# Performance work log

Measured on AMD Instinct MI355X. Metric: run time of the kernel, lower is better.

The kernel has to match this reference:

```python
import math
import jax, jax.numpy as jnp
from jax import lax
import numpy as np


D_MODEL = 2048
BATCH = 2
SEQ = 16384
DEPTH = 1

HEAD_DIM = 128
NSA_HEADS = 8
NSA_KV_GROUPS = 2
NSA_HPG = NSA_HEADS // NSA_KV_GROUPS
CMP_LEN = 32
CMP_STRIDE = 16
SEL_LEN = 64
SEL_TOPK = 16
WINDOW = 512
CMP_HIDDEN = 256
NSA_Q_BLOCK = 64
NSA_WIDTH = NSA_HEADS * HEAD_DIM
DIFF_HEADS = 4
DIFF_V_DIM = 2 * HEAD_DIM
DIFF_Q_BLOCK = 128
DIFF_WIDTH = DIFF_HEADS * DIFF_V_DIM
REL_BUCKETS = 32
REL_MAX_EXACT = 16
REL_MAX_DIST = 128
N_BIAS_HEADS = NSA_HEADS + DIFF_HEADS
D_FF = -(-8 * D_MODEL // (3 * 256)) * 256

EPS = 1e-6
NEG = -1e30
BIG = 1e30

SPLIT_SIZES = (
    NSA_HEADS * HEAD_DIM,
    NSA_KV_GROUPS * HEAD_DIM,
    NSA_KV_GROUPS * HEAD_DIM,
    NSA_KV_GROUPS * HEAD_DIM,
    NSA_KV_GROUPS * HEAD_DIM,
    NSA_KV_GROUPS * HEAD_DIM,
    NSA_KV_GROUPS * HEAD_DIM,
    NSA_HEADS * 3,
    DIFF_HEADS * 2 * HEAD_DIM,
    DIFF_HEADS * 2 * HEAD_DIM,
    DIFF_HEADS * DIFF_V_DIM,
    2 * D_MODEL,
)
D_IN_PROJ = int(sum(SPLIT_SIZES))
SPLIT_POINTS = tuple(int(v) for v in np.cumsum(SPLIT_SIZES)[:-1])


def rms_norm(x, g):
    xf = x.astype(jnp.float32)
    y = xf * lax.rsqrt(jnp.mean(xf * xf, axis=-1, keepdims=True) + EPS)
    return (y * g.astype(jnp.float32)).astype(x.dtype)


def masked_softmax(logits, mask):
    z = jnp.where(mask, logits, NEG)
    m = jnp.max(z, axis=-1, keepdims=True)
    e = jnp.where(mask, jnp.exp(z - m), 0.0)
    return e / jnp.maximum(jnp.sum(e, axis=-1, keepdims=True), 1e-30)


def t5_bucket(rel):
    n = jnp.maximum(rel, 0)
    nf = jnp.maximum(n, 1).astype(jnp.float32)
    large = REL_MAX_EXACT + (jnp.log(nf / REL_MAX_EXACT) / math.log(REL_MAX_DIST / REL_MAX_EXACT)
                             * (REL_BUCKETS - REL_MAX_EXACT)).astype(jnp.int32)
    large = jnp.minimum(large, REL_BUCKETS - 1)
    return jnp.where(n < REL_MAX_EXACT, n, large)


def compress_blocks(kv, pe, w1, w2):
    B, G, S, D = kv.shape
    halves = kv.reshape(B, G, S // CMP_STRIDE, CMP_STRIDE, D)
    nxt = jnp.pad(halves[:, :, 1:], ((0, 0), (0, 0), (0, 1), (0, 0), (0, 0)))
    blocks = jnp.concatenate([halves, nxt], axis=3) + pe
    hid = jax.nn.gelu(blocks.reshape(B, G, S // CMP_STRIDE, CMP_LEN * D) @ w1)
    return hid @ w2


def nsa_mixer(q, k_cmp, v_cmp, k_slc, v_slc, k_win, v_win, gates, table_nsa):
    B, G, P, S, D = q.shape
    scale = D ** -0.5
    n_cmp = S // CMP_STRIDE
    n_sel = S // SEL_LEN
    top_n = min(SEL_TOPK, n_sel)
    r_m = SEL_LEN // CMP_STRIDE
    r_n = CMP_LEN // CMP_STRIDE
    overlap = [sum(1 for m in range(r_m) for n in range(r_n) if m + n == s)
               for s in range(r_m + r_n - 1)]
    k_blk = k_slc.reshape(B, G, n_sel, SEL_LEN, D)
    v_blk = v_slc.reshape(B, G, n_sel, SEL_LEN, D)
    wpad = ((0, 0), (0, 0), (WINDOW, 0), (0, 0))
    k_wp = jnp.pad(k_win, wpad)
    v_wp = jnp.pad(v_win, wpad)
    c_end = jnp.arange(n_cmp, dtype=jnp.int32) * CMP_STRIDE + CMP_LEN - 1
    blk_ids = jnp.arange(n_sel, dtype=jnp.int32)
    sel_off = jnp.arange(SEL_LEN, dtype=jnp.int32)
    bi = jnp.arange(B)[:, None, None, None]
    gi = jnp.arange(G)[None, :, None, None]
    gi5 = gi[..., None]
    span = NSA_Q_BLOCK + WINDOW

    def block(i):
        t0 = i * NSA_Q_BLOCK
        tpos = t0 + jnp.arange(NSA_Q_BLOCK, dtype=jnp.int32)
        qb = lax.dynamic_slice_in_dim(q, t0, NSA_Q_BLOCK, axis=3)
        gb = lax.dynamic_slice_in_dim(gates, t0, NSA_Q_BLOCK, axis=3)
        rel_c = tpos[:, None] - c_end[None, :]
        bias_c = jnp.transpose(table_nsa[t5_bucket(rel_c)], (2, 3, 0, 1)).astype(jnp.float32)
        s_c = jnp.einsum('bgpqd,bgcd->bgpqc', qb, k_cmp).astype(jnp.float32) * scale + bias_c
        p_c = masked_softmax(s_c, rel_c >= 0)
        o_c = jnp.einsum('bgpqc,bgcd->bgpqd', p_c.astype(v_cmp.dtype), v_cmp)
        imp = jnp.pad(p_c.sum(axis=2), ((0, 0), (0, 0), (0, 0), (0, len(overlap) - 1)))
        p_slc = sum(w * imp[..., s: s + n_cmp: r_m] for s, w in enumerate(overlap))
        j_t = (tpos // SEL_LEN)[:, None]
        forced = (blk_ids == 0) | (blk_ids == j_t) | (blk_ids == j_t - 1)
        score = jnp.where(forced, BIG, jnp.where(blk_ids > j_t, NEG, p_slc))
        _, idx = lax.top_k(score, top_n)
        ks = k_blk[bi, gi, idx]
        vs = v_blk[bi, gi, idx]
        spos = idx[..., None] * SEL_LEN + sel_off
        rel_s = tpos[:, None, None] - spos
        bias_s = jnp.moveaxis(table_nsa[t5_bucket(rel_s), gi5], -1, 2).astype(jnp.float32)
        s_s = jnp.einsum('bgpqd,bgqnld->bgpqnl', qb, ks).astype(jnp.float32) * scale + bias_s
        m_sel = top_n * SEL_LEN
        p_s = masked_softmax(s_s.reshape(B, G, P, NSA_Q_BLOCK, m_sel),
                             (rel_s >= 0).reshape(B, G, 1, NSA_Q_BLOCK, m_sel))
        o_s = jnp.einsum('bgpqm,bgqmd->bgpqd', p_s.astype(vs.dtype),
                         vs.reshape(B, G, NSA_Q_BLOCK, m_sel, D))
        kwb = lax.dynamic_slice_in_dim(k_wp, t0, span, axis=2)
        vwb = lax.dynamic_slice_in_dim(v_wp, t0, span, axis=2)
        wpos = t0 - WINDOW + jnp.arange(span, dtype=jnp.int32)
        rel_w = tpos[:, None] - wpos[None, :]
        mask_w = (rel_w >= 0) & (rel_w < WINDOW) & (wpos[None, :] >= 0)
        bias_w = jnp.transpose(table_nsa[t5_bucket(rel_w)], (2, 3, 0, 1)).astype(jnp.float32)
        s_w = jnp.einsum('bgpqd,bgkd->bgpqk', qb, kwb).astype(jnp.float32) * scale + bias_w
        p_w = masked_softmax(s_w, mask_w)
        o_w = jnp.einsum('bgpqk,bgkd->bgpqd', p_w.astype(vwb.dtype), vwb)
        return gb[..., 0:1] * o_c + gb[..., 1:2] * o_s + gb[..., 2:3] * o_w

    out = lax.map(block, jnp.arange(S // NSA_Q_BLOCK, dtype=jnp.int32))
    return out.transpose(1, 0, 4, 2, 3, 5).reshape(B, S, G * P * D)


def diff_mixer(q1, q2, k1, k2, v, lam, table_diff):
    B, H, S, D = q1.shape
    scale = D ** -0.5
    kpos = jnp.arange(S, dtype=jnp.int32)

    def block(i):
        t0 = i * DIFF_Q_BLOCK
        tpos = t0 + jnp.arange(DIFF_Q_BLOCK, dtype=jnp.int32)
        rel = tpos[:, None] - kpos[None, :]
        mask = rel >= 0
        bias = jnp.transpose(table_diff[t5_bucket(rel)], (2, 0, 1)).astype(jnp.float32)
        q1b = lax.dynamic_slice_in_dim(q1, t0, DIFF_Q_BLOCK, axis=2)
        q2b = lax.dynamic_slice_in_dim(q2, t0, DIFF_Q_BLOCK, axis=2)
        a1 = masked_softmax(jnp.einsum('bhqd,bhkd->bhqk', q1b, k1).astype(jnp.float32) * scale + bias, mask)
        a2 = masked_softmax(jnp.einsum('bhqd,bhkd->bhqk', q2b, k2).astype(jnp.float32) * scale + bias, mask)
        a = a1 - lam * a2
        return jnp.einsum('bhqk,bhkd->bhqd', a.astype(v.dtype), v)

    out = lax.map(block, jnp.arange(S // DIFF_Q_BLOCK, dtype=jnp.int32))
    return out.transpose(1, 2, 0, 3, 4).reshape(B, H, S, v.shape[-1])


def setup_inputs(seed: int = 0) -> dict:
    key = jax.random.key(seed)
    ks = jax.random.split(key, 24)

    def nrm(k, shape, scale):
        return jax.random.normal(k, shape, jnp.float32) * scale

    kvin = CMP_LEN * HEAD_DIM
    return {
        'x': nrm(ks[0], (BATCH, SEQ, D_MODEL), 1.0),
        'norm_mix_g': 1.0 + nrm(ks[1], (DEPTH, D_MODEL), 0.02),
        'w_in': nrm(ks[2], (DEPTH, D_MODEL, D_IN_PROJ), D_MODEL ** -0.5),
        'cmp_pe_k': nrm(ks[3], (DEPTH, CMP_LEN, HEAD_DIM), 0.1),
        'cmp_pe_v': nrm(ks[4], (DEPTH, CMP_LEN, HEAD_DIM), 0.1),
        'cmp_w1_k': nrm(ks[5], (DEPTH, kvin, CMP_HIDDEN), kvin ** -0.5),
        'cmp_w2_k': nrm(ks[6], (DEPTH, CMP_HIDDEN, HEAD_DIM), CMP_HIDDEN ** -0.5),
        'cmp_w1_v': nrm(ks[7], (DEPTH, kvin, CMP_HIDDEN), kvin ** -0.5),
        'cmp_w2_v': nrm(ks[8], (DEPTH, CMP_HIDDEN, HEAD_DIM), CMP_HIDDEN ** -0.5),
        'diff_lq1': nrm(ks[9], (DEPTH, HEAD_DIM), 0.1),
        'diff_lk1': nrm(ks[10], (DEPTH, HEAD_DIM), 0.1),
        'diff_lq2': nrm(ks[11], (DEPTH, HEAD_DIM), 0.1),
        'diff_lk2': nrm(ks[12], (DEPTH, HEAD_DIM), 0.1),
        'diff_head_g': 1.0 + nrm(ks[13], (DEPTH, DIFF_HEADS, DIFF_V_DIM), 0.02),
        'w_up_nsa': nrm(ks[14], (DEPTH, NSA_WIDTH, D_MODEL), NSA_WIDTH ** -0.5),
        'w_up_diff': nrm(ks[15], (DEPTH, DIFF_WIDTH, D_MODEL), DIFF_WIDTH ** -0.5),
        'w_out': nrm(ks[16], (DEPTH, D_MODEL, D_MODEL), D_MODEL ** -0.5),
        'norm_ff_g': 1.0 + nrm(ks[17], (DEPTH, D_MODEL), 0.02),
        'w_ff_in': nrm(ks[18], (DEPTH, D_MODEL, 2 * D_FF), D_MODEL ** -0.5),
        'w_ff_out': nrm(ks[19], (DEPTH, D_FF, D_MODEL), D_FF ** -0.5),
        'rel_bias_table': nrm(ks[20], (REL_BUCKETS, N_BIAS_HEADS), 0.1),
        'norm_final_g': 1.0 + nrm(ks[21], (D_MODEL,), 0.02),
    }


def reference(x, norm_mix_g, w_in, cmp_pe_k, cmp_pe_v, cmp_w1_k, cmp_w2_k, cmp_w1_v, cmp_w2_v,
              diff_lq1, diff_lk1, diff_lq2, diff_lk2, diff_head_g, w_up_nsa, w_up_diff, w_out,
              norm_ff_g, w_ff_in, w_ff_out, rel_bias_table, norm_final_g):
    B, S, _ = x.shape
    G, P, HD = NSA_KV_GROUPS, NSA_HPG, HEAD_DIM
    table_nsa = rel_bias_table[:, :NSA_HEADS].reshape(REL_BUCKETS, G, P)
    table_diff = rel_bias_table[:, NSA_HEADS:]

    def groups(t, n):
        return t.reshape(B, S, n, -1).transpose(0, 2, 1, 3)

    for l in range(DEPTH):
        h = rms_norm(x, norm_mix_g[l])
        proj = h @ w_in[l]
        (q_n, kc, vc, ksl, vsl, kw, vw, g_n, q_d, k_d, v_d, g_m) = jnp.split(proj, SPLIT_POINTS, axis=-1)
        q_n = q_n.reshape(B, S, G, P, HD).transpose(0, 2, 3, 1, 4)
        k_cmp = compress_blocks(groups(kc, G), cmp_pe_k[l], cmp_w1_k[l], cmp_w2_k[l])
        v_cmp = compress_blocks(groups(vc, G), cmp_pe_v[l], cmp_w1_v[l], cmp_w2_v[l])
        nsa_gates = jax.nn.sigmoid(g_n.reshape(B, S, G, P, 3).transpose(0, 2, 3, 1, 4))
        o_nsa = nsa_mixer(q_n, k_cmp, v_cmp, groups(ksl, G), groups(vsl, G),
                          groups(kw, G), groups(vw, G), nsa_gates, table_nsa)
        q_d = q_d.reshape(B, S, DIFF_HEADS, 2, HD)
        k_d = k_d.reshape(B, S, DIFF_HEADS, 2, HD)
        q1 = q_d[:, :, :, 0].transpose(0, 2, 1, 3)
        q2 = q_d[:, :, :, 1].transpose(0, 2, 1, 3)
# ... rest of the reference not shown
```

## Files before the change

### kernel.hip

```cpp
#include <hip/hip_runtime.h>
#include <hip/hip_cooperative_groups.h>
#include <cstdio>
#include <cstdint>
namespace cg = cooperative_groups;

#ifndef MK_N_LAUNCHES
#define MK_N_LAUNCHES 1
#endif
#define CMP_IN_P4 1
#define DUP_MASK 0x0

#define LAS __attribute__((address_space(3)))
typedef unsigned short bf16_t;
typedef short bf16x8 __attribute__((ext_vector_type(8)));
typedef short s16x4 __attribute__((ext_vector_type(4)));
typedef float f32x4 __attribute__((ext_vector_type(4)));
typedef float f32x16 __attribute__((ext_vector_type(16)));
typedef unsigned u32x4 __attribute__((ext_vector_type(4)));
typedef unsigned u32x2 __attribute__((ext_vector_type(2)));

constexpr int SEQ = 16384, NBATCH = 2, TOK = NBATCH * SEQ, DM = 2048, DFF = 5632, HD = 128;
constexpr int NPROJ_SRC = 9752, NPROJ = 9984;
constexpr int KCROWS = SEQ + 16;
constexpr float SM_SCALE = 0.08838834764831845f;
// ... 42 lines not shown

__device__ __forceinline__ unsigned cvtpk(float lo, float hi) { unsigned r; asm volatile("v_cvt_pk_bf16_f32 %0, %1, %2" : "=v"(r) : "v"(lo), "v"(hi)); return r; }
__device__ __forceinline__ float bf2f(unsigned short h) { return __uint_as_float((unsigned)h << 16); }
__device__ __forceinline__ float sigmoidf_(float x) { return __builtin_amdgcn_rcpf(1.f + __builtin_amdgcn_exp2f(-1.4426950408889634f * x)); }
__device__ __forceinline__ int lane_id() {
    unsigned l; asm volatile("v_mbcnt_lo_u32_b32 %0, -1, 0\n\tv_mbcnt_hi_u32_b32 %0, -1, %0" : "=v"(l)); return (int)(l & 63u); }
__device__ __forceinline__ float xor1_(float v) { return __int_as_float(__builtin_amdgcn_update_dpp(0, __float_as_int(v), 0xB1, 0xf, 0xf, false)); }
#define DPP_F(v, ctrl) __int_as_float(__builtin_amdgcn_update_dpp(0, __float_as_int(v), ctrl, 0xf, 0xf, false))
__device__ __forceinline__ float row16_sum(float v) {
    v += DPP_F(v, 0xB1); v += DPP_F(v, 0x4E); v += DPP_F(v, 0x141); v += DPP_F(v, 0x140); return v; }
__device__ __forceinline__ float wave_sum(float v) {
    v = row16_sum(v);
    { auto rr = __builtin_amdgcn_permlane16_swap(__float_as_uint(v), __float_as_uint(v), false, false); v = __uint_as_float(rr[0]) + __uint_as_float(rr[1]); }
    { auto rr = __builtin_amdgcn_permlane32_swap(__float_as_uint(v), __float_as_uint(v), false, false); v = __uint_as_float(rr[0]) + __uint_as_float(rr[1]); }
    return v;
}

namespace pg8 {
constexpr int BM = 256, BK = 64, HALF = 128, HTB = HALF * BK * 2, STAGE_BYTES = 8 * HTB, NXCD = 8, WGM = 8;
__host__ __device__ __forceinline__ int lds_byte(int r, int c) { const int st = (r >> 4) * 2 + (c >> 5), rr = r & 15, cc = c & 31, ob = rr * 64 + cc * 2; return st * 1024 + (ob ^ (((ob >> 9) & 1) << 5)); }
__host__ __device__ __forceinline__ void stage_rc(int b, int& R, int& C) { const int st = b / 1024, sb = b % 1024, swz = sb ^ (((sb >> 9) & 1) << 5); R = (st >> 1) * 16 + swz / 64; C = (st & 1) * 32 + (swz % 64) / 2; }
__host__ __device__ __forceinline__ int perm32(int rho) { const int n = rho >> 4, i = rho & 15; return 8 * (i >> 2) + 4 * n + (i & 3); }
struct Unit { int pm, pn; };
struct Gemm { const bf16_t* A; const bf16_t* Bt; int M, N, K, lda, tps; size_t slab; };
struct StaticOrder {
    int nM, nN, nwg, G, c;
    __device__ void init(int M, int N, int G_, int c_) { nM = M / BM; nN = N / BM; nwg = nM * nN; G = G_; c = c_; }
    __device__ bool next(int i, Unit& u) const {
        const long L = (long)i * G + c; if (L >= nwg) return false;
        int wgid = (int)L; { const int q = nwg / NXCD, r = nwg % NXCD, xcd = wgid % NXCD, off = wgid / NXCD; wgid = (xcd < r ? xcd * (q + 1) : r * (q + 1) + (xcd - r) * q) + off; }
        const int nig = WGM * nN, gid = wgid / nig, fm = gid * WGM, gsz = (nM - fm) < WGM ? (nM - fm) : WGM;
        u.pm = fm + ((wgid % nig) % gsz); u.pn = (wgid % nig) / gsz; return true;
    }
    __device__ __forceinline__ bool first(Unit& u, int, LAS unsigned char*) { return next(0, u); }
    __device__ __forceinline__ bool advance(int ui, Unit& u, int, LAS unsigned char*) { return next(ui + 1, u); }
};
struct QueueOrder {
    int nM, nN, start, cnt; unsigned* ctr; unsigned id_nxt, pend;
    __device__ void init(int M, int N, int xq, unsigned* ctr_) { nM = M / BM; nN = N / BM; const int nwg = nM * nN, q = nwg / NXCD, r = nwg % NXCD;
        cnt = q + (xq < r ? 1 : 0); start = xq < r ? xq * (q + 1) : r * (q + 1) + (xq - r) * q; ctr = ctr_ + xq; id_nxt = 0u; pend = 0u; }
    __device__ __forceinline__ bool decode(unsigned off, Unit& u) const { if (off >= (unsigned)cnt) return false; const int wgid = start + (int)off;
        const int nig = WGM * nN, gid = wgid / nig, fm = gid * WGM, gsz = (nM - fm) < WGM ? (nM - fm) : WGM;
        u.pm = fm + ((wgid % nig) % gsz); u.pn = (wgid % nig) / gsz; return true; }
    __device__ __forceinline__ bool first(Unit& u, int tid, LAS unsigned char* lds) {
        volatile LAS unsigned* qw = (volatile LAS unsigned*)(lds + STAGE_BYTES + 64);
        if (tid == 0) { const unsigned a0 = atomicAdd(ctr, 1u), a1 = atomicAdd(ctr, 1u); qw[0] = a0; qw[1] = a1; }
        asm volatile("s_waitcnt vmcnt(0) lgkmcnt(0)" ::: "memory"); __builtin_amdgcn_s_barrier(); __builtin_amdgcn_s_barrier(); asm volatile("" ::: "memory");
        const unsigned i0 = (unsigned)__builtin_amdgcn_readfirstlane((int)qw[0]); id_nxt = (unsigned)__builtin_amdgcn_readfirstlane((int)qw[1]);
        asm volatile("s_waitcnt lgkmcnt(0)" ::: "memory"); __builtin_amdgcn_s_barrier(); asm volatile("" ::: "memory");
        if (tid == 0) pend = atomicAdd(ctr, 1u);
        return decode(i0, u);
    }
    __device__ __forceinline__ bool advance(int, Unit& u, int tid, LAS unsigned char* lds) {
        volatile LAS unsigned* qw = (volatile LAS unsigned*)(lds + STAGE_BYTES + 64);
        const bool ok = decode(id_nxt, u);
        if (tid == 0) qw[0] = pend;
        asm volatile("s_waitcnt lgkmcnt(0)" ::: "memory"); __builtin_amdgcn_s_barrier(); __builtin_amdgcn_s_barrier(); asm volatile("" ::: "memory");
        id_nxt = (unsigned)__builtin_amdgcn_readfirstlane((int)qw[0]); asm volatile("s_waitcnt lgkmcnt(0)" ::: "memory");
        if (tid == 0) pend = atomicAdd(ctr, 1u);
        return ok;
    }
};
template <class Epi, class Sched>
__device__ __forceinline__ void gemm_phase(LAS unsigned char* lds, const Gemm g, Sched& S, const Epi& E, const int wid) {
    const int lane = lane_id(), tid = wid * 64 + lane, wr = wid >> 2, wc = wid & 3, fr = lane & 15, fq = lane >> 4;
    const int K = g.K, nt = K / BK, lda = g.lda;
    unsigned voffA[2], voffB[2];
#pragma unroll
    for (int i = 0; i < 2; ++i) { int R, C; stage_rc(tid * 16 + i * 8192, R, C); const int Rb = (R & ~31) + perm32(R & 31);
        voffA[i] = (unsigned)(R * lda + C) * 2u; voffB[i] = (unsigned)(Rb * K + C) * 2u; }
    const size_t kstep = (size_t)(BK * 2);
    const size_t hstepA = (size_t)HALF * lda * 2, hstepB = (size_t)HALF * K * 2;
    const unsigned ldsw = (unsigned)wid * 1024u;
    const int aoff = lds_byte(wr * 64 + fr, fq * 8), boff = lds_byte(wc * 32 + fr, fq * 8);
#define PG8_TILEA(pm) ((const char*)g.A + ((size_t)((pm) / g.tps) * g.slab + (size_t)((pm) % g.tps) * 256 * lda) * 2)
#define PG8_TILEB(pn) ((const char*)g.Bt + (size_t)(pn) * 2 * hstepB)
#define PG8_SA(b, h) (((b) * 2 + (h)) * HTB)
#define PG8_SB(b, h) ((4 + (b) * 2 + (h)) * HTB)
#define PG8_STAGE(bufoff, gbase, voff) do { _Pragma("unroll") for (int _i = 0; _i < 2; ++_i) \
        __builtin_amdgcn_global_load_lds((const unsigned*)((const char*)(gbase) + (voff)[_i]), (LAS unsigned*)(lds + (bufoff) + ldsw + _i * 8192), 16, 0, 0); } while (0)
#define PG8_LDA(dst, b, h) do { _Pragma("unroll") for (int m = 0; m < 4; ++m) _Pragma("unroll") for (int k = 0; k < 2; ++k) dst[m][k] = *(const LAS bf16x8*)(lds + PG8_SA(b, h) + aoff + m * 2048 + k * 1024); } while (0)
#define PG8_LDB(dst, b, h) do { _Pragma("unroll") for (int n = 0; n < 2; ++n) _Pragma("unroll") for (int k = 0; k < 2; ++k) dst[n][k] = *(const LAS bf16x8*)(lds + PG8_SB(b, h) + boff + n * 2048 + k * 1024); } while (0)
#define PG8_MMA(ai, bj, At, Bt) do { __builtin_amdgcn_s_setprio(1); _Pragma("unroll") for (int m = 0; m < 4; ++m) _Pragma("unroll") for (int n = 0; n < 2; ++n) _Pragma("unroll") for (int k = 0; k < 2; ++k) \
        acc[ai][bj][m][n] = __builtin_amdgcn_mfma_f32_16x16x32_bf16(Bt[n][k], At[m][k], acc[ai][bj][m][n], 0, 0, 0); __builtin_amdgcn_s_setprio(0); } while (0)
#define PG8_WAIT_V(n) asm volatile("s_waitcnt vmcnt(" #n ")" ::: "memory")
#define PG8_WAIT_L(n) asm volatile("s_waitcnt lgkmcnt(" #n ")" ::: "memory")
#define PG8_BAR __builtin_amdgcn_s_barrier()
#define PG8_SCHED __builtin_amdgcn_sched_barrier(0)
    Unit cur, nxt; int ui = 0;
    if (!S.first(cur, tid, lds)) return;
    f32x4 acc[2][2][4][2];
#pragma unroll
    for (int a = 0; a < 2; ++a)
#pragma unroll
        for (int b = 0; b < 2; ++b)
#pragma unroll
            for (int m = 0; m < 4; ++m)
#pragma unroll
                for (int n = 0; n < 2; ++n) acc[a][b][m][n] = (f32x4){0.f, 0.f, 0.f, 0.f};
    bf16x8 At[4][2], B0[2][2], B1[2][2];
    const char* cA = PG8_TILEA(cur.pm); const char* cB = PG8_TILEB(cur.pn);
    PG8_STAGE(PG8_SB(0, 0), cB, voffB); PG8_STAGE(PG8_SB(0, 1), cB + hstepB, voffB); PG8_STAGE(PG8_SA(0, 0), cA, voffA); PG8_STAGE(PG8_SA(0, 1), cA + hstepA, voffA);
    if (wr == 1) PG8_BAR;
    PG8_WAIT_V(2); PG8_BAR;
    PG8_STAGE(PG8_SB(1, 0), cB + kstep, voffB); PG8_STAGE(PG8_SA(1, 0), cA + kstep, voffA); PG8_STAGE(PG8_SB(1, 1), cB + hstepB + kstep, voffB);
    PG8_WAIT_V(6); PG8_BAR;
    for (;;) {
        const bool has_next = S.advance(ui, nxt, tid, lds);
        const char* nA = has_next ? PG8_TILEA(nxt.pm) : cA; const char* nB = has_next ? PG8_TILEB(nxt.pn) : cB;
        for (int t = 0; t < nt; t += 2) {
            const bool last = (t == nt - 2);
            const char* a1 = cA + (size_t)(t + 1) * kstep;
            const char* a2 = last ? nA : cA + (size_t)(t + 2) * kstep; const char* b2 = last ? nB : cB + (size_t)(t + 2) * kstep;
            const char* a3 = a2 + kstep; const char* b3 = b2 + kstep;
            PG8_LDB(B0, 0, 0); PG8_LDB(B1, 0, 1); PG8_SCHED; PG8_LDA(At, 0, 0); PG8_STAGE(PG8_SA(1, 1), a1 + hstepA, voffA);
            PG8_WAIT_V(8); PG8_WAIT_L(0); PG8_BAR; PG8_MMA(0, 0, At, B0); PG8_MMA(0, 1, At, B1); PG8_BAR; PG8_SCHED;
            PG8_LDA(At, 0, 1); PG8_STAGE(PG8_SB(0, 0), b2, voffB); PG8_STAGE(PG8_SB(0, 1), b2 + hstepB, voffB); PG8_STAGE(PG8_SA(0, 0), a2, voffA);
            PG8_WAIT_V(8); PG8_WAIT_L(0); PG8_BAR; PG8_MMA(1, 0, At, B0); PG8_MMA(1, 1, At, B1); PG8_BAR; PG8_SCHED;
            PG8_LDB(B0, 1, 0); PG8_LDB(B1, 1, 1); PG8_SCHED; PG8_LDA(At, 1, 0); PG8_STAGE(PG8_SA(0, 1), a2 + hstepA, voffA);
            PG8_WAIT_V(8); PG8_WAIT_L(0); PG8_BAR; PG8_MMA(0, 0, At, B0); PG8_MMA(0, 1, At, B1); PG8_BAR; PG8_SCHED;
            PG8_LDA(At, 1, 1); PG8_STAGE(PG8_SB(1, 0), b3, voffB); PG8_STAGE(PG8_SB(1, 1), b3 + hstepB, voffB); PG8_STAGE(PG8_SA(1, 0), a3, voffA);
            PG8_WAIT_V(8); PG8_WAIT_L(0); PG8_BAR; PG8_MMA(1, 0, At, B0); PG8_MMA(1, 1, At, B1); PG8_BAR; PG8_SCHED;
        }
        if (wr == 0) PG8_BAR;
        E(acc, cur, wr, wc, fr, fq);
        if (!has_next) break;
#pragma unroll
        for (int a = 0; a < 2; ++a)
#pragma unroll
            for (int b = 0; b < 2; ++b)
#pragma unroll
                for (int m = 0; m < 4; ++m)
#pragma unroll
                    for (int n = 0; n < 2; ++n) acc[a][b][m][n] = (f32x4){0.f, 0.f, 0.f, 0.f};
        cur = nxt; cA = nA; cB = nB; ++ui;
        if (wr == 1) PG8_BAR;
    }
    PG8_WAIT_V(0);
    PG8_BAR;
#undef PG8_TILEA
#undef PG8_TILEB
// ... 201 lines not shown
      pmax = fmaxf(__uint_as_float(rr[0]), __uint_as_float(rr[1])); }
    constexpr float C2 = 1.4426950408889634f * SM_SCALE;
    if (__builtin_expect(__all((pmax - m_reg) * SM_SCALE <= THR), 1)) { mn = m_reg; alpha = 1.f; }
    else { mn = fmaxf(m_reg, pmax); alpha = __builtin_amdgcn_exp2f((m_reg - mn) * C2); m_reg = mn; }
    const float mnL = -mn * C2;
#pragma unroll
    for (int r = 0; r < 16; ++r) p0[r] = fmaf(p0[r], C2, mnL);
#pragma unroll
    for (int r = 0; r < 16; ++r) p1[r] = fmaf(p1[r], C2, mnL);
#pragma unroll
    for (int r = 0; r < 16; ++r) p0[r] = __builtin_amdgcn_exp2f(p0[r]);
}
#define PK4(P, B_, OUT) do { unsigned a0 = cvtpk(P[B_+0], P[B_+1]), a1 = cvtpk(P[B_+2], P[B_+3]);                          \
        unsigned b0 = cvtpk(P[B_+4], P[B_+5]), b1 = cvtpk(P[B_+6], P[B_+7]);                                             \
        auto r0 = __builtin_amdgcn_permlane32_swap(a0, b0, false, false); auto r1 = __builtin_amdgcn_permlane32_swap(a1, b1, false, false); \
        u32x4 w = {r0[0], r1[0], r0[1], r1[1]}; OUT = *reinterpret_cast<bf16x8*>(&w); } while (0)
__device__ __forceinline__ void finishSM(f32x16& p0, f32x16& p1, float alpha, float& l_reg, bf16x8& pa0, bf16x8& pa1, bf16x8& pa2, bf16x8& pa3) {
#pragma unroll
    for (int r = 0; r < 16; ++r) p1[r] = __builtin_amdgcn_exp2f(p1[r]);
    float ps = 0;
#pragma unroll
    for (int r = 0; r < 16; ++r) ps += p0[r];
#pragma unroll
    for (int r = 0; r < 16; ++r) ps += p1[r];
    { auto rr = __builtin_amdgcn_permlane32_swap(__float_as_uint(ps), __float_as_uint(ps), false, false);
      ps = __uint_as_float(rr[0]) + __uint_as_float(rr[1]); }
    l_reg = l_reg * alpha + ps;
    PK4(p0, 0, pa0); PK4(p0, 8, pa1); PK4(p1, 0, pa2); PK4(p1, 8, pa3);
}
template <int KB, bool SK>
__device__ __forceinline__ void qkt(f32x16& p0, f32x16& p1, const char* K_lds, int r32, int hi, const bf16x8* qr, bool act) {
    if (SK && !act) return;
    p0 = f32x16{}; p1 = f32x16{};
    const char* kb[4];
#pragma unroll
    for (int dd = 0; dd < 4; ++dd) kb[dd] = K_lds + KB * SHM_K + KSWZ(r32, (dd * 16 + hi * 8) * 2);
#pragma unroll
    for (int d0 = 0; d0 < 8; ++d0) { const char* a = kb[d0 & 3] + (d0 >> 2) * 128;
        bf16x8 b0 = *reinterpret_cast<const bf16x8*>(a);
        bf16x8 b1 = *reinterpret_cast<const bf16x8*>(a + 32 * 256);
        p0 = __builtin_amdgcn_mfma_f32_32x32x16_bf16(b0, qr[d0], p0, 0, 0, 0);
        p1 = __builtin_amdgcn_mfma_f32_32x32x16_bf16(b1, qr[d0], p1, 0, 0, 0); }
}
template <int VB, bool SK>
__device__ __forceinline__ void pv_tile(f32x16* o, int vb0, bf16x8 pa0, bf16x8 pa1, bf16x8 pa2, bf16x8 pa3, bool act) {
    if (SK && !act) return;
#define TRRD(dst, off) asm volatile("ds_read_b64_tr_b16 %0, %1 offset:%2" : "=&v"(dst) : "v"(vb0), "i"(off) : "memory")
#define PV_D0(d0) do { s16x4 l0, l1, l2, l3, h0, h1, h2, h3; constexpr int b_ = VB * SHM_V + v_rd_off(d0, 0, 0); \
        TRRD(l0, b_); TRRD(h0, b_ + 2048); TRRD(l1, b_ + 4096); TRRD(h1, b_ + 6144); TRRD(l2, b_ + 8192); TRRD(h2, b_ + 10240); TRRD(l3, b_ + 12288); TRRD(h3, b_ + 14336); \
        asm volatile("s_waitcnt lgkmcnt(0)" ::: "memory"); SBAR();   \
        o[d0] = __builtin_amdgcn_mfma_f32_32x32x16_bf16(pa0, (bf16x8){l0[0], l0[1], l0[2], l0[3], h0[0], h0[1], h0[2], h0[3]}, o[d0], 0, 0, 0);   \
        o[d0] = __builtin_amdgcn_mfma_f32_32x32x16_bf16(pa1, (bf16x8){l1[0], l1[1], l1[2], l1[3], h1[0], h1[1], h1[2], h1[3]}, o[d0], 0, 0, 0);   \
        o[d0] = __builtin_amdgcn_mfma_f32_32x32x16_bf16(pa2, (bf16x8){l2[0], l2[1], l2[2], l2[3], h2[0], h2[1], h2[2], h2[3]}, o[d0], 0, 0, 0);   \
        o[d0] = __builtin_amdgcn_mfma_f32_32x32x16_bf16(pa3, (bf16x8){l3[0], l3[1], l3[2], l3[3], h3[0], h3[1], h3[2], h3[3]}, o[d0], 0, 0, 0); } while (0)
    PV_D0(0); PV_D0(1); PV_D0(2); PV_D0(3);
#undef PV_D0
#undef TRRD
}

__device__ __forceinline__ void pv_tile2(f32x16* o, f32x16* o2, int vb0, bf16x8 pa0, bf16x8 pa1, bf16x8 pa2, bf16x8 pa3) {
#define TRRD(dst, off) asm volatile("ds_read_b64_tr_b16 %0, %1 offset:%2" : "=&v"(dst) : "v"(vb0), "i"(off) : "memory")
#define PV2_D0(d0) do { s16x4 l0, l1, l2, l3, h0, h1, h2, h3, L0, L1, L2, L3, H0, H1, H2, H3; constexpr int b_ = v_rd_off(d0, 0, 0), c_ = SHM_V + v_rd_off(d0, 0, 0); \
        TRRD(l0, b_); TRRD(h0, b_ + 2048); TRRD(L0, c_); TRRD(H0, c_ + 2048); TRRD(l1, b_ + 4096); TRRD(h1, b_ + 6144); TRRD(L1, c_ + 4096); TRRD(H1, c_ + 6144); \
        TRRD(l2, b_ + 8192); TRRD(h2, b_ + 10240); TRRD(L2, c_ + 8192); TRRD(H2, c_ + 10240); TRRD(l3, b_ + 12288); TRRD(h3, b_ + 14336); TRRD(L3, c_ + 12288); TRRD(H3, c_ + 14336); \
        asm volatile("s_waitcnt lgkmcnt(0)" ::: "memory"); SBAR();   \
        o[d0]  = __builtin_amdgcn_mfma_f32_32x32x16_bf16(pa0, (bf16x8){l0[0], l0[1], l0[2], l0[3], h0[0], h0[1], h0[2], h0[3]}, o[d0], 0, 0, 0);   \
        o2[d0] = __builtin_amdgcn_mfma_f32_32x32x16_bf16(pa0, (bf16x8){L0[0], L0[1], L0[2], L0[3], H0[0], H0[1], H0[2], H0[3]}, o2[d0], 0, 0, 0);  \
        o[d0]  = __builtin_amdgcn_mfma_f32_32x32x16_bf16(pa1, (bf16x8){l1[0], l1[1], l1[2], l1[3], h1[0], h1[1], h1[2], h1[3]}, o[d0], 0, 0, 0);   \
        o2[d0] = __builtin_amdgcn_mfma_f32_32x32x16_bf16(pa1, (bf16x8){L1[0], L1[1], L1[2], L1[3], H1[0], H1[1], H1[2], H1[3]}, o2[d0], 0, 0, 0);  \
        o[d0]  = __builtin_amdgcn_mfma_f32_32x32x16_bf16(pa2, (bf16x8){l2[0], l2[1], l2[2], l2[3], h2[0], h2[1], h2[2], h2[3]}, o[d0], 0, 0, 0);   \
        o2[d0] = __builtin_amdgcn_mfma_f32_32x32x16_bf16(pa2, (bf16x8){L2[0], L2[1], L2[2], L2[3], H2[0], H2[1], H2[2], H2[3]}, o2[d0], 0, 0, 0);  \
        o[d0]  = __builtin_amdgcn_mfma_f32_32x32x16_bf16(pa3, (bf16x8){l3[0], l3[1], l3[2], l3[3], h3[0], h3[1], h3[2], h3[3]}, o[d0], 0, 0, 0);   \
        o2[d0] = __builtin_amdgcn_mfma_f32_32x32x16_bf16(pa3, (bf16x8){L3[0], L3[1], L3[2], L3[3], H3[0], H3[1], H3[2], H3[3]}, o2[d0], 0, 0, 0); } while (0)
    PV2_D0(0); PV2_D0(1); PV2_D0(2); PV2_D0(3);
#undef PV2_D0
#undef TRRD
}

struct BlockRef { const bf16_t* Q; const bf16_t* K; const bf16_t* V; bf16_t* O; int P0; const float* tb; const unsigned* sel; const bf16_t* V2; bf16_t* O2; };
struct Seam { bf16x8 qr[8]; bf16x8 st_v0, st_v1, st_k0, st_k1; };
__device__ __forceinline__ int swa_jlo(int P0, int W) { const int lowk = P0 - W + 1; return lowk > 0 ? lowk / KVBLK : 0; }
#define ROW(p, k0, rr) ((const bf16_t*)((const char*)((p) + (size_t)((k0) + ((rr) - sr)) * D) + loff))
#define VMW() asm volatile("s_waitcnt vmcnt(0)" ::: "memory")
#define VMWN(n) asm volatile("s_waitcnt vmcnt(%0)" :: "i"(n) : "memory")
#define SLOAD_H(Kp, Vp, k0) do { S.st_v0 = load8(ROW(Vp, k0, sr)); S.st_v1 = load8(ROW(Vp, k0, 32 + sr));              \
                         S.st_k0 = load8(ROW(Kp, k0, sr)); S.st_k1 = load8(ROW(Kp, k0, 32 + sr)); } while (0)
#define SWRITE_HK(bf) do { *(bf16x8*)(K_lds + (bf) * SHM_K + kws) = S.st_k0; *(bf16x8*)(K_lds + (bf) * SHM_K + kws + 32 * 256) = S.st_k1; } while (0)
#define SWRITE_HV(bf) do { *(bf16x8*)(V_lds + (bf) * SHM_V + vst0) = S.st_v0; *(bf16x8*)(V_lds + (bf) * SHM_V + vst1) = S.st_v1; } while (0)
#define SWRITE_H(bf) do { SWRITE_HV(bf); SWRITE_HK(bf); } while (0)
template <int MODE> __device__ __forceinline__ int mode_w() { return MODE == 1 ? 512 : (1 << 30); }
template <int MODE> __device__ __forceinline__ size_t qrow_off(int wid, int r) { return MODE == 2 ? ((size_t)(r >> 3) * SEQ + wid * 8 + (r & 7)) * D : (size_t)(wid * QBLK + r) * D; }
__device__ __forceinline__ void sel_stage(const BlockRef& b, char* lds, int par, int wid) {
    const int tid = wid * 64 + lane_id();
    if (tid < 128) { const u32x4 w = *(const u32x4*)(b.sel + (size_t)(b.P0 + (tid >> 1)) * 8 + (tid & 1) * 4);
        *(u32x4*)(lds + LDS_SEL + par * 2048 + (tid >> 1) * 32 + (tid & 1) * 16) = w; }
}
template <int MODE>
__device__ __forceinline__ void attn_prime(const BlockRef& cur, char* lds, Seam& S, int par, const int wid) {
    const int W = mode_w<MODE>();
    const int lane = lane_id(), tid = wid * 64 + lane, r32 = lane & 31, hi = lane >> 5;
    const int sr = tid >> 4, sc = (tid & 15) * 8, kws = KSWZ(sr, sc * 2); char* K_lds = lds + 2 * SHM_V;
    const unsigned loff = (unsigned)(sr * D + sc) * 2u;
    const int kb0 = swa_jlo(cur.P0, W) * KVBLK;
#pragma unroll
    for (int d0 = 0; d0 < 8; ++d0) S.qr[d0] = load8(cur.Q + qrow_off<MODE>(wid, r32) + d0 * 16 + hi * 8);
    if (MODE == 2) sel_stage(cur, lds, par, wid);
    SLOAD_H(cur.K, cur.V, kb0); VMW(); SWRITE_HK(0);
// ... 501 lines not shown
#define SEAM(k) do { if (IN(k) && IN((k) + 1)) cg::this_grid().sync(); } while (0)
#ifndef DUP_MASK
#define DUP_MASK 0
#endif
#define REPS(k) for (int rep_ = 0; rep_ <= ((DUP_MASK >> (k)) & 1); ++rep_)
#define REPSYNC() do { if (rep_ == 0 && false) {} } while (0)
    const float* x = args.in[I_X];
    float* out = args.out;
    bf16_t* XN = (bf16_t*)(ws + WS_XN);

    REPS(0) if (IN(0)) {
        if (rep_) cg::this_grid().sync();
        LAS float* scr = (LAS float*)(ldsl + wave * 16384);
        constexpr int I0 = 32 * (NPROJ / 32), I1 = I0 + 32 * (2 * DFF / 32), I2 = I1 + (DFF / 64) * (DM / 32), I3 = I2 + 32 * (DM / 32), I4 = I3 + 16 * (DM / 32), I5 = I4 + 16 * (DM / 32),
                      I6 = I5 + 64 * 8, I7 = I6 + 64 * 8, I8 = I7 + 4 * 8, I9 = I8 + 4 * 8;
        for (int it = gw; it < I9; it += NGW) {
            if (it < I0)      transpose_item<1>(args.in[I_WIN], DM, NPROJ_SRC, (bf16_t*)(ws + WS_WIN), NPROJ / 32, scr, it, lane);
            else if (it < I1) transpose_item<2>(args.in[I_WFFI], DM, 2 * DFF, (bf16_t*)(ws + WS_WFFI), 2 * DFF / 32, scr, it - I0, lane);
            else if (it < I2) transpose_item<0>(args.in[I_WFFO], DFF, DM, (bf16_t*)(ws + WS_WFFO), DM / 32, scr, it - I1, lane);
            else if (it < I3) transpose_item<0>(args.in[I_WOUT], DM, DM, (bf16_t*)(ws + WS_WOUT), DM / 32, scr, it - I2, lane);
            else if (it < I4) transpose_item<0>(args.in[I_WUPN], 1024, DM, (bf16_t*)(ws + WS_WUPN), DM / 32, scr, it - I3, lane);
            else if (it < I5) transpose_item<0>(args.in[I_WUPD], 1024, DM, (bf16_t*)(ws + WS_WUPD), DM / 32, scr, it - I4, lane);
            else if (it < I6) transpose_item<0>(args.in[I_W1K], 4096, 256, (bf16_t*)(ws + WS_W1K), 8, scr, it - I5, lane);
            else if (it < I7) transpose_item<0>(args.in[I_W1V], 4096, 256, (bf16_t*)(ws + WS_W1V), 8, scr, it - I6, lane);
            else if (it < I8) transpose_item<3>(args.in[I_W2K], 256, 128, (bf16_t*)(ws + WS_W2K), 8, scr, it - I7, lane);
            else              transpose_item<3>(args.in[I_W2V], 256, 128, (bf16_t*)(ws + WS_W2V), 8, scr, it - I8, lane);
        }
        for (int m = gw; m < TOK; m += NGW) rms_row<true>(x + (size_t)m * DM, args.in[I_NMG], XN + (size_t)m * DM, lane);
        for (int o = gw; o < 512; o += NGW) {
            const int kv = o >> 8, n = o & 255; const float* pe = args.in[kv ? I_PEV : I_PEK]; const float* w1 = args.in[kv ? I_W1V : I_W1K];
            float s = 0.f; for (int k = lane; k < 4096; k += 64) s += pe[k] * w1[(size_t)k * 256 + n];
            s = wave_sum(s); if (lane == 0) ((float*)(ws + (kv ? WS_BV : WS_BK)))[n] = s;
        }
        if (bx == 0 && tid < 64) ((unsigned*)ws)[tid] = 0u;
        { const int gt = bx * 512 + tid;
          if (gt < 2048) { const int slab = gt >> 8, off = (gt & 255) * 8; bf16_t* p = (bf16_t*)(ws + (slab < 4 ? WS_KC : WS_VC)) + ((size_t)(slab & 3) * KCROWS + SEQ) * 128 + off;
              *(u32x4*)p = (u32x4){0u, 0u, 0u, 0u}; } }
    }
    SEAM(0);
#ifdef EXTRA_SYNCS
    for (int es = 0; es < EXTRA_SYNCS; ++es) cg::this_grid().sync();
#endif
    REPS(1) if (IN(1)) {
        if (rep_) cg::this_grid().sync();
        pg8::Gemm g{XN, (const bf16_t*)(ws + WS_WIN), TOK, NPROJ, DM, DM, TOK / 256, 0};
        pg8::QueueOrder S; S.init(TOK, NPROJ, bx & 7, (unsigned*)ws + 32);
        pg8::EpiProj E{ws};
        pg8::gemm_phase(ldsl, g, S, E, wave);
    }
    SEAM(1);
    REPS(2) if (IN(2) && !CMP_IN_P4) {
        if (rep_) cg::this_grid().sync();
        for (int kv = 0; kv < 2; ++kv) {
            pg8::Gemm g{(const bf16_t*)(ws + (kv ? WS_VC : WS_KC)), (const bf16_t*)(ws + (kv ? WS_W1V : WS_W1K)), 4096, 256, 4096, 2048, 4, (size_t)KCROWS * 128};
            pg8::StaticOrder S; S.init(4096, 256, G, (bx + 128 * kv) % G);
            pg8::EpiCmp1 E{(bf16_t*)(ws + (kv ? WS_HV : WS_HK)), (const float*)(ws + (kv ? WS_BV : WS_BK))};
            pg8::gemm_phase(ldsl, g, S, E, wave);
        }
    }
    if (!CMP_IN_P4) SEAM(2);
    REPS(3) if (IN(3) && !CMP_IN_P4) {
        if (rep_) cg::this_grid().sync();
        for (int kv = 0; kv < 2; ++kv) {
            pg8::Gemm g{(const bf16_t*)(ws + (kv ? WS_HV : WS_HK)), (const bf16_t*)(ws + (kv ? WS_W2V : WS_W2K)), 4096, 256, 256, 256, 16, 0};
            pg8::StaticOrder S; S.init(4096, 256, G, (bx + 128 * kv) % G);
            pg8::EpiCmp2 E{(bf16_t*)(ws + (kv ? WS_VCMP : WS_KCMP))};
            pg8::gemm_phase(ldsl, g, S, E, wave);
        }
    }
    if (!CMP_IN_P4) SEAM(3);
    REPS(4) if (IN(4)) {
        if (rep_) cg::this_grid().sync();
        if (CMP_IN_P4) {
            for (int u = bx; u < 32; u += G) {
                const int kv = u >> 4, pm = u & 15;
                {
                    const bf16_t* A = (const bf16_t*)(ws + (kv ? WS_VC : WS_KC)) + (size_t)(pm >> 2) * KCROWS * 128 + (size_t)(pm & 3) * 256 * 2048;
                    pg8::Gemm g{A, (const bf16_t*)(ws + (kv ? WS_W1V : WS_W1K)), 256, 256, 4096, 2048, 1, 0};
                    pg8::StaticOrder S; S.init(256, 256, 1, 0);
// ... 164 lines not shown
        if (rep_) cg::this_grid().sync();
#ifdef PROBE8
        { pg8::Gemm g{(const bf16_t*)(ws + WS_ONSA), (const bf16_t*)(ws + WS_WUPN), TOK, DM, 1024, 1024, TOK / 256, 0};
          pg8::StaticOrder S; S.init(TOK, DM, G, bx); pg8::EpiUp<0> E{(bf16_t*)(ws + WS_QN), (const bf16_t*)(ws + WS_GM)}; pg8::gemm_phase(ldsl, g, S, E, wave); }
        { pg8::Gemm g{(const bf16_t*)(ws + WS_OD), (const bf16_t*)(ws + WS_WUPD), TOK, DM, 1024, 1024, TOK / 256, 0};
          pg8::StaticOrder S; S.init(TOK, DM, G, bx); pg8::EpiUp<1> E{(bf16_t*)(ws + WS_QN), (const bf16_t*)(ws + WS_GM)}; pg8::gemm_phase(ldsl, g, S, E, wave); }
        cg::this_grid().sync();
#endif
        pg8::Gemm g{(const bf16_t*)(ws + WS_ONSA), (const bf16_t*)(ws + WS_WUPN), TOK, DM, 1024, 1024, TOK / 256, 0};
        pg8::StaticOrder S; S.init(TOK, DM, G, bx);
        pg8::EpiUp<0> E{(bf16_t*)(ws + WS_MIX), (const bf16_t*)(ws + WS_GM)};
        pg8::gemm_phase(ldsl, g, S, E, wave);
    }
    if (IN(9)) {
        pg8::Gemm g{(const bf16_t*)(ws + WS_OD), (const bf16_t*)(ws + WS_WUPD), TOK, DM, 1024, 1024, TOK / 256, 0};
        pg8::StaticOrder S; S.init(TOK, DM, G, bx);
        pg8::EpiUp<1> E{(bf16_t*)(ws + WS_MIX), (const bf16_t*)(ws + WS_GM)};
        pg8::gemm_phase(ldsl, g, S, E, wave);
    }
    SEAM(9);
    REPS(10) if (IN(10)) {
        if (rep_) cg::this_grid().sync();
        pg8::Gemm g{(const bf16_t*)(ws + WS_MIX), (const bf16_t*)(ws + WS_WOUT), TOK, DM, DM, DM, TOK / 256, 0};
        pg8::StaticOrder S; S.init(TOK, DM, G, bx);
        pg8::EpiRes E{x, out};
        pg8::gemm_phase(ldsl, g, S, E, wave);
    }
    SEAM(10);
    REPS(11) if (IN(11)) { if (rep_) cg::this_grid().sync(); for (int m = gw; m < TOK; m += NGW) rms_row<true>(out + (size_t)m * DM, args.in[I_NFG], XN + (size_t)m * DM, lane); }
    SEAM(11);
    REPS(12) if (IN(12)) {
        if (rep_) cg::this_grid().sync();
        pg8::Gemm g{XN, (const bf16_t*)(ws + WS_WFFI), TOK, 2 * DFF, DM, DM, TOK / 256, 0};
        pg8::QueueOrder S; S.init(TOK, 2 * DFF, bx & 7, (unsigned*)ws + 40);
        pg8::EpiSwiglu E{(bf16_t*)(ws + WS_HID)};
        pg8::gemm_phase(ldsl, g, S, E, wave);
    }
    SEAM(12);
    if (IN(13)) {
        pg8::Gemm g{(const bf16_t*)(ws + WS_HID), (const bf16_t*)(ws + WS_WFFO), TOK, DM, DFF, DFF, TOK / 256, 0};
        pg8::StaticOrder S; S.init(TOK, DM, G, bx);
#ifdef PROBE13
        { pg8::EpiRes E0{out, (float*)(ws + WS_GM)}; pg8::gemm_phase(ldsl, g, S, E0, wave); cg::this_grid().sync(); }
#endif
        pg8::EpiRes E{out, out};
        pg8::gemm_phase(ldsl, g, S, E, wave);
    }
    SEAM(13);
#ifdef PROBE14
    if (IN(14)) { for (int m = gw; m < TOK; m += NGW) rms_row<false>(out + (size_t)m * DM, args.in[I_NFIN], (float*)(ws + WS_GM) + (size_t)m * DM, lane); cg::this_grid().sync(); }
#endif
    if (IN(14)) { for (int m = gw; m < TOK; m += NGW) rms_row<false>(out + (size_t)m * DM, args.in[I_NFIN], out + (size_t)m * DM, lane); }
#undef IN
#undef SEAM
#undef lane
#undef tid
}

extern "C" void kernel_launch(void* const* d_in, const int* in_sizes, int n_in, void* d_out, int out_size, void* d_ws, size_t ws_size, hipStream_t stream) {
    static int grid = 0;
    if (grid == 0) {
        if (n_in != 22 || out_size != TOK * DM || ws_size < WS_END) { fprintf(stderr, "kernel_launch: unexpected shapes (n_in %d out %d ws %zu need %zu)\n", n_in, out_size, ws_size, (size_t)WS_END); grid = -1; return; }
        int dev = 0, cus = 0, per_cu = 0;
        (void)hipGetDevice(&dev); (void)hipDeviceGetAttribute(&cus, hipDeviceAttributeMultiprocessorCount, dev);
        if (hipFuncSetAttribute((const void*)mega_fwd, hipFuncAttributeMaxDynamicSharedMemorySize, LDS_BYTES) != hipSuccess) { fprintf(stderr, "kernel_launch: hipFuncSetAttribute failed\n"); grid = -1; return; }
        (void)hipOccupancyMaxActiveBlocksPerMultiprocessor(&per_cu, (const void*)mega_fwd, 512, LDS_BYTES);
        (void)hipGetLastError();
// ... 18 lines not shown
```

Measured before the change: 7.512 ms.

## Replace atomic work-queue GEMM scheduling with static order and raise MFMA priority in attention

Removes the per-XCD atomic-counter work queue (QueueOrder) from the input-projection and FFN-in GEMMs and uses the static round-robin tile order instead, dropping the atomics and extra barriers per tile. It also wraps the attention QK^T and PV MFMA sequences in s_setprio raises so matrix work from those waves gets issue priority. Static ordering loses dynamic load balancing across workgroups, so uneven progress between CUs may cause tail imbalance.

```diff
diff --git a/kernel.hip b/kernel.hip
--- a/kernel.hip
+++ b/kernel.hip
@@ -98,37 +98,9 @@
         const int nig = WGM * nN, gid = wgid / nig, fm = gid * WGM, gsz = (nM - fm) < WGM ? (nM - fm) : WGM;
         u.pm = fm + ((wgid % nig) % gsz); u.pn = (wgid % nig) / gsz; return true;
     }
-    __device__ __forceinline__ bool first(Unit& u, int, LAS unsigned char*) { return next(0, u); }
-    __device__ __forceinline__ bool advance(int ui, Unit& u, int, LAS unsigned char*) { return next(ui + 1, u); }
 };
-struct QueueOrder {
-    int nM, nN, start, cnt; unsigned* ctr; unsigned id_nxt, pend;
-    __device__ void init(int M, int N, int xq, unsigned* ctr_) { nM = M / BM; nN = N / BM; const int nwg = nM * nN, q = nwg / NXCD, r = nwg % NXCD;
-        cnt = q + (xq < r ? 1 : 0); start = xq < r ? xq * (q + 1) : r * (q + 1) + (xq - r) * q; ctr = ctr_ + xq; id_nxt = 0u; pend = 0u; }
-    __device__ __forceinline__ bool decode(unsigned off, Unit& u) const { if (off >= (unsigned)cnt) return false; const int wgid = start + (int)off;
-        const int nig = WGM * nN, gid = wgid / nig, fm = gid * WGM, gsz = (nM - fm) < WGM ? (nM - fm) : WGM;
-        u.pm = fm + ((wgid % nig) % gsz); u.pn = (wgid % nig) / gsz; return true; }
-    __device__ __forceinline__ bool first(Unit& u, int tid, LAS unsigned char* lds) {
-        volatile LAS unsigned* qw = (volatile LAS unsigned*)(lds + STAGE_BYTES + 64);
-        if (tid == 0) { const unsigned a0 = atomicAdd(ctr, 1u), a1 = atomicAdd(ctr, 1u); qw[0] = a0; qw[1] = a1; }
-        asm volatile("s_waitcnt vmcnt(0) lgkmcnt(0)" ::: "memory"); __builtin_amdgcn_s_barrier(); __builtin_amdgcn_s_barrier(); asm volatile("" ::: "memory");
-        const unsigned i0 = (unsigned)__builtin_amdgcn_readfirstlane((int)qw[0]); id_nxt = (unsigned)__builtin_amdgcn_readfirstlane((int)qw[1]);
-        asm volatile("s_waitcnt lgkmcnt(0)" ::: "memory"); __builtin_amdgcn_s_barrier(); asm volatile("" ::: "memory");
-        if (tid == 0) pend = atomicAdd(ctr, 1u);
-        return decode(i0, u);
-    }
-    __device__ __forceinline__ bool advance(int, Unit& u, int tid, LAS unsigned char* lds) {
-        volatile LAS unsigned* qw = (volatile LAS unsigned*)(lds + STAGE_BYTES + 64);
-        const bool ok = decode(id_nxt, u);
-        if (tid == 0) qw[0] = pend;
-        asm volatile("s_waitcnt lgkmcnt(0)" ::: "memory"); __builtin_amdgcn_s_barrier(); __builtin_amdgcn_s_barrier(); asm volatile("" ::: "memory");
-        id_nxt = (unsigned)__builtin_amdgcn_readfirstlane((int)qw[0]); asm volatile("s_waitcnt lgkmcnt(0)" ::: "memory");
-        if (tid == 0) pend = atomicAdd(ctr, 1u);
-        return ok;
-    }
-};
-template <class Epi, class Sched>
-__device__ __forceinline__ void gemm_phase(LAS unsigned char* lds, const Gemm g, Sched& S, const Epi& E, const int wid) {
+template <class Epi>
+__device__ __forceinline__ void gemm_phase(LAS unsigned char* lds, const Gemm g, const StaticOrder& S, const Epi& E, const int wid) {
     const int lane = lane_id(), tid = wid * 64 + lane, wr = wid >> 2, wc = wid & 3, fr = lane & 15, fq = lane >> 4;
     const int K = g.K, nt = K / BK, lda = g.lda;
     unsigned voffA[2], voffB[2];
@@ -154,7 +126,7 @@
 #define PG8_BAR __builtin_amdgcn_s_barrier()
 #define PG8_SCHED __builtin_amdgcn_sched_barrier(0)
     Unit cur, nxt; int ui = 0;
-    if (!S.first(cur, tid, lds)) return;
+    if (!S.next(0, cur)) return;
     f32x4 acc[2][2][4][2];
 #pragma unroll
     for (int a = 0; a < 2; ++a)
@@ -172,7 +144,7 @@
     PG8_STAGE(PG8_SB(1, 0), cB + kstep, voffB); PG8_STAGE(PG8_SA(1, 0), cA + kstep, voffA); PG8_STAGE(PG8_SB(1, 1), cB + hstepB + kstep, voffB);
     PG8_WAIT_V(6); PG8_BAR;
     for (;;) {
-        const bool has_next = S.advance(ui, nxt, tid, lds);
+        const bool has_next = S.next(ui + 1, nxt);
         const char* nA = has_next ? PG8_TILEA(nxt.pm) : cA; const char* nB = has_next ? PG8_TILEB(nxt.pn) : cB;
         for (int t = 0; t < nt; t += 2) {
             const bool last = (t == nt - 2);
@@ -440,6 +412,7 @@
 __device__ __forceinline__ void qkt(f32x16& p0, f32x16& p1, const char* K_lds, int r32, int hi, const bf16x8* qr, bool act) {
     if (SK && !act) return;
     p0 = f32x16{}; p1 = f32x16{};
+    __builtin_amdgcn_s_setprio(1);
     const char* kb[4];
 #pragma unroll
     for (int dd = 0; dd < 4; ++dd) kb[dd] = K_lds + KB * SHM_K + KSWZ(r32, (dd * 16 + hi * 8) * 2);
@@ -449,6 +422,7 @@
         bf16x8 b1 = *reinterpret_cast<const bf16x8*>(a + 32 * 256);
         p0 = __builtin_amdgcn_mfma_f32_32x32x16_bf16(b0, qr[d0], p0, 0, 0, 0);
         p1 = __builtin_amdgcn_mfma_f32_32x32x16_bf16(b1, qr[d0], p1, 0, 0, 0); }
+    __builtin_amdgcn_s_setprio(0);
 }
 template <int VB, bool SK>
 __device__ __forceinline__ void pv_tile(f32x16* o, int vb0, bf16x8 pa0, bf16x8 pa1, bf16x8 pa2, bf16x8 pa3, bool act) {
@@ -461,7 +435,7 @@
         o[d0] = __builtin_amdgcn_mfma_f32_32x32x16_bf16(pa1, (bf16x8){l1[0], l1[1], l1[2], l1[3], h1[0], h1[1], h1[2], h1[3]}, o[d0], 0, 0, 0);   \
         o[d0] = __builtin_amdgcn_mfma_f32_32x32x16_bf16(pa2, (bf16x8){l2[0], l2[1], l2[2], l2[3], h2[0], h2[1], h2[2], h2[3]}, o[d0], 0, 0, 0);   \
         o[d0] = __builtin_amdgcn_mfma_f32_32x32x16_bf16(pa3, (bf16x8){l3[0], l3[1], l3[2], l3[3], h3[0], h3[1], h3[2], h3[3]}, o[d0], 0, 0, 0); } while (0)
-    PV_D0(0); PV_D0(1); PV_D0(2); PV_D0(3);
+    __builtin_amdgcn_s_setprio(1); PV_D0(0); PV_D0(1); PV_D0(2); PV_D0(3); __builtin_amdgcn_s_setprio(0);
 #undef PV_D0
 #undef TRRD
 }
@@ -480,7 +454,7 @@
         o2[d0] = __builtin_amdgcn_mfma_f32_32x32x16_bf16(pa2, (bf16x8){L2[0], L2[1], L2[2], L2[3], H2[0], H2[1], H2[2], H2[3]}, o2[d0], 0, 0, 0);  \
         o[d0]  = __builtin_amdgcn_mfma_f32_32x32x16_bf16(pa3, (bf16x8){l3[0], l3[1], l3[2], l3[3], h3[0], h3[1], h3[2], h3[3]}, o[d0], 0, 0, 0);   \
         o2[d0] = __builtin_amdgcn_mfma_f32_32x32x16_bf16(pa3, (bf16x8){L3[0], L3[1], L3[2], L3[3], H3[0], H3[1], H3[2], H3[3]}, o2[d0], 0, 0, 0); } while (0)
-    PV2_D0(0); PV2_D0(1); PV2_D0(2); PV2_D0(3);
+    __builtin_amdgcn_s_setprio(1); PV2_D0(0); PV2_D0(1); PV2_D0(2); PV2_D0(3); __builtin_amdgcn_s_setprio(0);
 #undef PV2_D0
 #undef TRRD
 }
@@ -1048,7 +1022,7 @@
             float s = 0.f; for (int k = lane; k < 4096; k += 64) s += pe[k] * w1[(size_t)k * 256 + n];
             s = wave_sum(s); if (lane == 0) ((float*)(ws + (kv ? WS_BV : WS_BK)))[n] = s;
         }
-        if (bx == 0 && tid < 64) ((unsigned*)ws)[tid] = 0u;
+        if (bx == 0 && tid < 32) ((unsigned*)ws)[tid] = 0u;
         { const int gt = bx * 512 + tid;
           if (gt < 2048) { const int slab = gt >> 8, off = (gt & 255) * 8; bf16_t* p = (bf16_t*)(ws + (slab < 4 ? WS_KC : WS_VC)) + ((size_t)(slab & 3) * KCROWS + SEQ) * 128 + off;
               *(u32x4*)p = (u32x4){0u, 0u, 0u, 0u}; } }
@@ -1060,7 +1034,7 @@
     REPS(1) if (IN(1)) {
         if (rep_) cg::this_grid().sync();
         pg8::Gemm g{XN, (const bf16_t*)(ws + WS_WIN), TOK, NPROJ, DM, DM, TOK / 256, 0};
-        pg8::QueueOrder S; S.init(TOK, NPROJ, bx & 7, (unsigned*)ws + 32);
+        pg8::StaticOrder S; S.init(TOK, NPROJ, G, bx);
         pg8::EpiProj E{ws};
         pg8::gemm_phase(ldsl, g, S, E, wave);
     }
@@ -1291,7 +1265,7 @@
     REPS(12) if (IN(12)) {
         if (rep_) cg::this_grid().sync();
         pg8::Gemm g{XN, (const bf16_t*)(ws + WS_WFFI), TOK, 2 * DFF, DM, DM, TOK / 256, 0};
-        pg8::QueueOrder S; S.init(TOK, 2 * DFF, bx & 7, (unsigned*)ws + 40);
+        pg8::StaticOrder S; S.init(TOK, 2 * DFF, G, bx);
         pg8::EpiSwiglu E{(bf16_t*)(ws + WS_HID)};
         pg8::gemm_phase(ldsl, g, S, E, wave);
     }
```

New measurement: 7.463 ms. About the same (-0.7%).
